# Kernel optimization log

Measured on AMD Instinct MI355X. Metric: run time of the kernel, lower is better.

## Reference

```python
import math
import jax
import jax.numpy as jnp
from jax import lax

D_MODEL = 2048
BATCH = 2
SEQ = 8192
DEPTH = 4

GRID_W = 64
CTX_LEN = 256
A_HEADS = 8
A_HEAD_DIM = 128
A_WIDTH = A_HEADS * A_HEAD_DIM
B_HEADS = 8
B_HEAD_DIM = 128
B_WIDTH = B_HEADS * B_HEAD_DIM
SHORT_CONV = 4
CHUNK = 64
RNN_WIDTH = D_MODEL
RNN_BLOCKS = 8
RNN_BLOCK = RNN_WIDTH // RNN_BLOCKS
RNN_CONV = 4
RG_C = 8.0
FFN_HIDDEN = ((8 * D_MODEL + 3 * 256 - 1) // (3 * 256)) * 256
N_EVEN = (DEPTH + 1) // 2
N_ODD = DEPTH // 2
DN_ALPHA = (2 * DEPTH) ** 0.25
DN_BETA = (8 * DEPTH) ** -0.25
EPS = 1e-6
EVEN_SPLIT_SIZES = (A_WIDTH, A_WIDTH, A_WIDTH, A_WIDTH, A_WIDTH, B_WIDTH, B_WIDTH, B_WIDTH, B_WIDTH, 2 * B_HEADS, 2 * B_HEADS)
EVEN_IN = 5 * A_WIDTH + 4 * B_WIDTH + 4 * B_HEADS


def _layer_norm(x, g, b):
    xf = x.astype(jnp.float32)
    mu = jnp.mean(xf, axis=-1, keepdims=True)
    var = jnp.mean(jnp.square(xf - mu), axis=-1, keepdims=True)
    return ((xf - mu) * lax.rsqrt(var + EPS) * g + b).astype(x.dtype)


def _rms_heads(o, w):
    of = o.astype(jnp.float32)
    of = of * lax.rsqrt(jnp.mean(jnp.square(of), axis=-1, keepdims=True) + EPS)
    return (of.reshape(o.shape[:2] + (-1,)) * w).astype(o.dtype)


def _l2norm(t):
    tf = t.astype(jnp.float32)
    return (tf * lax.rsqrt(jnp.sum(jnp.square(tf), axis=-1, keepdims=True) + EPS)).astype(t.dtype)


def _dwconv(x, w):
    k_w = w.shape[0]
    t_len = x.shape[1]
    left = k_w // 2
    xp = jnp.pad(x, ((0, 0), (left, k_w - 1 - left), (0, 0)))
    out = xp[:, 0:t_len] * w[0]
    for k in range(1, k_w):
        out = out + xp[:, k:k + t_len] * w[k]
    return out


def _split_cols(p, sizes):
    out, start = [], 0
    for s in sizes:
        out.append(p[..., start:start + s])
        start += s
    return out


def _to_chunks(t):
    bsz, t_len = t.shape[:2]
    t = t.reshape((bsz, t_len // CHUNK, CHUNK) + t.shape[2:])
    return jnp.swapaxes(jnp.moveaxis(t, 1, 0), 2, 3)


def _from_chunks(o):
    o = jnp.moveaxis(jnp.swapaxes(o, 2, 3), 0, 1)
    return o.reshape((o.shape[0], -1) + o.shape[3:])


def _hgrn2_scan(q, k, log_f, v, s0):
    dt = v.dtype
    q, k, log_f, v = (_to_chunks(t.astype(jnp.float32)) for t in (q, k, log_f, v))
    g_cum = jnp.cumsum(log_f, axis=-2)
    causal = jnp.tril(jnp.ones((CHUNK, CHUNK), dtype=bool))

    def step(s, inp):
        qc, kc, gc, vc = inp
        diff = gc[..., :, None, :] - gc[..., None, :, :]
        decay = jnp.exp(jnp.where(causal[:, :, None], diff, -jnp.inf))
        scores = jnp.einsum('bhtc,bhsc,bhtsc->bhts', qc, kc, decay)
        o = jnp.einsum('bhtc,bhcv->bhtv', qc * jnp.exp(gc), s) + jnp.einsum('bhts,bhsv->bhtv', scores, vc)
        g_last = gc[..., -1:, :]
        s = jnp.exp(g_last[..., 0, :])[..., None] * s + jnp.einsum('bhsc,bhsv->bhcv', kc * jnp.exp(g_last - gc), vc)
        return s, o

    s_final, o = lax.scan(step, s0, (q, k, g_cum, v))
    return _from_chunks(o).astype(dt), s_final


def _gdn_scan(q, k, v, g, beta, s0):
    dt = v.dtype
    dv = v.shape[-1]
    q, k, v, g, beta = (_to_chunks(t.astype(jnp.float32)) for t in (q, k, v, g, beta))
    g_cum = jnp.cumsum(g, axis=-1)
    causal = jnp.tril(jnp.ones((CHUNK, CHUNK), dtype=bool))
    strict = jnp.tril(jnp.ones((CHUNK, CHUNK), dtype=bool), -1)
    decay = jnp.exp(jnp.where(causal, g_cum[..., :, None] - g_cum[..., None, :], -jnp.inf))
    kb = k * beta[..., None]
    a_mat = jnp.where(strict, jnp.einsum('nbhtd,nbhsd->nbhts', kb, k) * decay, 0.0)
    rhs = jnp.concatenate([v * beta[..., None], kb * jnp.exp(g_cum)[..., None]], axis=-1)
    sol = lax.linalg.triangular_solve(jnp.eye(CHUNK, dtype=jnp.float32) + a_mat, rhs, left_side=True, lower=True)
    u, w = sol[..., :dv], sol[..., dv:]
    attn = jnp.einsum('nbhtd,nbhsd->nbhts', q, k) * decay

    def step(s, inp):
        qc, kc, gc, uc, wc, ac = inp
        v_new = uc - jnp.einsum('bhtc,bhcv->bhtv', wc, s)
        o = jnp.einsum('bhtc,bhcv->bhtv', qc * jnp.exp(gc)[..., None], s) + jnp.einsum('bhts,bhsv->bhtv', ac, v_new)
        g_last = gc[..., -1:]
        s = jnp.exp(g_last)[..., None] * s + jnp.einsum('bhsc,bhsv->bhcv', kc * jnp.exp(g_last - gc)[..., None], v_new)
        return s, o

    s_final, o = lax.scan(step, s0, (q, k, g_cum, u, w, attn))
    return _from_chunks(o).astype(dt), s_final


def _linear_scan(log_a, b, h0):
    dt = b.dtype
    a = jnp.exp(log_a.astype(jnp.float32))
    b = b.astype(jnp.float32)
    b = b.at[:, 0].add(a[:, 0] * h0)

    def combine(left, right):
        return left[0] * right[0], right[0] * left[1] + right[1]

    _, h = lax.associative_scan(combine, (a, b), axis=1)
    return h.astype(dt), h[:, -1]


def _bidir(scan_fn, ctx_fwd, ctx_bwd, lat_fwd, lat_bwd, s0):
    rev = lambda args: tuple(jnp.flip(t, axis=1) for t in args)
    oc_f, sc_f = scan_fn(*ctx_fwd, s0)
    ol_f, _ = scan_fn(*lat_fwd, sc_f)
    oc_b, sc_b = scan_fn(*rev(ctx_bwd), s0)
    ol_b, _ = scan_fn(*rev(lat_bwd), sc_b)
    return oc_f + jnp.flip(oc_b, axis=1), ol_f + jnp.flip(ol_b, axis=1)


def _even_prep(h, w_in, conv_w, a_log, dt_bias, lb):
    bsz, t_len = h.shape[:2]
    heads = lambda t, n: t.reshape(bsz, t_len, n, -1)
    aq, ai, af_fwd, af_bwd, ag, bq, bk, bv, bz, ba, bb = _split_cols(h @ w_in, EVEN_SPLIT_SIZES)
    a_q = heads(jax.nn.silu(aq), A_HEADS) * A_HEAD_DIM ** -0.5
    a_v = heads(ai, A_HEADS)
    hgrn = []
    for f_pre in (af_fwd, af_bwd):
        log_f = heads(jnp.log(lb + (1.0 - lb) * jax.nn.sigmoid(f_pre)), A_HEADS)
        hgrn.append((a_q, -jnp.expm1(log_f), log_f, a_v))
    qkv = jax.nn.silu(_dwconv(jnp.concatenate([bq, bk, bv], axis=-1), conv_w))
    bq, bk, bv = jnp.split(qkv, 3, axis=-1)
    b_q = _l2norm(heads(bq, B_HEADS)) * B_HEAD_DIM ** -0.5
    b_k = _l2norm(heads(bk, B_HEADS))
    b_v = heads(bv, B_HEADS)
    g = -jnp.exp(a_log) * jax.nn.softplus(ba.reshape(bsz, t_len, 2, B_HEADS) + dt_bias)
    beta = jax.nn.sigmoid(bb.reshape(bsz, t_len, 2, B_HEADS))
    gdn = [(b_q, b_k, b_v, g[:, :, d], beta[:, :, d]) for d in range(2)]
    return hgrn, gdn, ag, bz


def _even_mixer(hx, hc, w_in, conv_w, a_log, dt_bias, lb, norm_a, norm_b, w_out, need_ctx):
    bsz = hx.shape[0]
    hgrn_x, gdn_x, ag_x, bz_x = _even_prep(hx, w_in, conv_w, a_log, dt_bias, lb)
    hgrn_c, gdn_c, ag_c, bz_c = _even_prep(hc, w_in, conv_w, a_log, dt_bias, lb)
    s0_a = jnp.zeros((bsz, A_HEADS, A_HEAD_DIM, A_HEAD_DIM), jnp.float32)
    s0_b = jnp.zeros((bsz, B_HEADS, B_HEAD_DIM, B_HEAD_DIM), jnp.float32)
    oa_c, oa_x = _bidir(_hgrn2_scan, hgrn_c[0], hgrn_c[1], hgrn_x[0], hgrn_x[1], s0_a)
    ob_c, ob_x = _bidir(_gdn_scan, gdn_c[0], gdn_c[1], gdn_x[0], gdn_x[1], s0_b)

    def merge(oa, ob, ag, bz):
        ya = _rms_heads(oa, norm_a) * jax.nn.silu(ag)
        yb = _rms_heads(ob, norm_b) * jax.nn.silu(bz)
        return jnp.concatenate([ya, yb], axis=-1) @ w_out

    yx = merge(oa_x, ob_x, ag_x, bz_x)
    yc = merge(oa_c, ob_c, ag_c, bz_c) if need_ctx else None
    return yx, yc


def _odd_prep(h, w_in, conv_w, conv_b, gate_w, gate_b, lam):
    bsz, t_len = h.shape[:2]
    y_br, x_br = jnp.split(h @ w_in, 2, axis=-1)
    xc = _dwconv(x_br, conv_w) + conv_b
    gates = jnp.einsum('btnk,dgnkj->dgbtnj', xc.reshape(bsz, t_len, RNN_BLOCKS, RNN_BLOCK), gate_w)
    gates = gates.reshape(2, 2, bsz, t_len, RNN_WIDTH) + gate_b[:, :, None, None, :]
    r = jax.nn.sigmoid(gates[:, 0])
    i = jax.nn.sigmoid(gates[:, 1])
    log_a = -RG_C * r * jax.nn.softplus(-lam)[:, None, None, :]
    b = jnp.sqrt(-jnp.expm1(2.0 * log_a)) * (i * xc)
    return jax.nn.gelu(y_br), [(log_a[d], b[d]) for d in range(2)]


def _odd_mixer(hx, hc, w_in, conv_w, conv_b, gate_w, gate_b, lam, w_out, need_ctx):
    bsz, n_tok = hx.shape[:2]
    rows = n_tok // GRID_W
    hx_col = hx.reshape(bsz, rows, GRID_W, -1).transpose(0, 2, 1, 3).reshape(bsz, n_tok, -1)
    gx, dx = _odd_prep(hx_col, w_in, conv_w, conv_b, gate_w, gate_b, lam)
    gc, dc = _odd_prep(hc, w_in, conv_w, conv_b, gate_w, gate_b, lam)
    h0 = jnp.zeros((bsz, RNN_WIDTH), jnp.float32)
    rc, rx = _bidir(_linear_scan, dc[0], dc[1], dx[0], dx[1], h0)
    yx = ((gx * rx) @ w_out).reshape(bsz, GRID_W, rows, -1).transpose(0, 2, 1, 3).reshape(bsz, n_tok, -1)
    yc = (gc * rc) @ w_out if need_ctx else None
    return yx, yc


def _ffn(h, w_gu, w_down):
    gte, up = jnp.split(h @ w_gu, 2, axis=-1)
    return (jax.nn.silu(gte) * up) @ w_down


def _modulation(cond, w, b):
    return jnp.split(jax.nn.silu(cond) @ w + b, 6, axis=-1)


def setup_inputs(seed: int = 0) -> dict:
    key = jax.random.key(seed)
    ks = jax.random.split(key, 32)
    f32 = jnp.float32
    nrm = lambda i, shape, s: jax.random.normal(ks[i], shape, f32) * s
    a_log = jnp.log(jax.random.uniform(ks[20], (N_EVEN, 2, B_HEADS), f32, 1.0, 16.0))
    dt = jnp.exp(jax.random.uniform(ks[21], (N_EVEN, 2, B_HEADS), f32, math.log(1e-3), math.log(1e-1)))
    dt_bias = dt + jnp.log(-jnp.expm1(-dt))
    a_pow = jax.random.uniform(ks[22], (N_ODD, 2, RNN_WIDTH), f32, 0.9, 0.999) ** (1.0 / RG_C)
    lam = jnp.log(a_pow) - jnp.log1p(-a_pow)
# ... rest of the reference not shown
```

## Files before the change

### kernel.hip

```cpp
#include <hip/hip_runtime.h>
#include <cstdio>
#include <cstdint>
#ifndef MK_ONE_LAUNCH
#define MK_ONE_LAUNCH 1
#endif
namespace pg8 {
#define PG8_LAS __attribute__((address_space(3)))
typedef unsigned short bf16_t;
typedef short bf16x8 __attribute__((ext_vector_type(8)));
typedef float f32x4 __attribute__((ext_vector_type(4)));
typedef unsigned u32x4 __attribute__((ext_vector_type(4)));
typedef unsigned u32x2 __attribute__((ext_vector_type(2)));
constexpr int BM = 256, BK = 64, HALF = 128, HTB = HALF * BK * 2  , STAGE_BYTES = 8 * HTB, NXCD = 8, WGM = 8;
__host__ __device__ __forceinline__ int lds_byte(int r, int c) { const int st = (r >> 4) * 2 + (c >> 5), rr = r & 15, cc = c & 31, ob = rr * 64 + cc * 2; return st * 1024 + (ob ^ (((ob >> 9) & 1) << 5)); }
__host__ __device__ __forceinline__ void stage_rc(int b, int& R, int& C) { const int st = b / 1024, sb = b % 1024, swz = sb ^ (((sb >> 9) & 1) << 5); R = (st >> 1) * 16 + swz / 64; C = (st & 1) * 32 + (swz % 64) / 2; }
__host__ __device__ __forceinline__ int perm32(int rho) { const int n = rho >> 4, i = rho & 15; return 8 * (i >> 2) + 4 * n + (i & 3); }

struct Unit { int pm, pn, ka; };
struct Gemm { const bf16_t* A; const bf16_t* Bt; int M, N, K, lda, ldb; };

struct StaticOrder {
    int nM, nN, nwg, G, c;
    __host__ __device__ void init(int M, int N, int G_, int c_) { nM = M / BM; nN = N / BM; nwg = nM * nN; G = G_; c = c_; }
    __host__ __device__ bool next(int i, Unit& u) const {
// ... 468 lines not shown
#pragma unroll
    for (int j = 0; j < 4; ++j) { const int n = (lane >> 3) + 8 * j; const LAS float* s = scr + (8 * c) * 33 + n;
        u32x4 o; o.x = pk2(s[0 * 33], s[1 * 33]); o.y = pk2(s[2 * 33], s[3 * 33]); o.z = pk2(s[4 * 33], s[5 * 33]); o.w = pk2(s[6 * 33], s[7 * 33]);
        *(u32x4*)(WT + (size_t)(n0 + n) * K + k0 + 8 * c) = o; }
    LDS_WAIT(); asm volatile("" ::: "memory");
}
__device__ __forceinline__ void gemv_item(const Args& a, int gi, int lane, float* PART) {
    const int l = gi / 384, c48 = (gi >> 3) % 48, kp = gi & 7, col = c48 * 256 + lane * 4;
    const float* W = a.in[4] + ((size_t)l * D + kp * 256) * 12288 + col;
    const float* c0 = a.in[1] + kp * 256; const float* c1 = c0 + D; const float* c2 = a.in[3] + kp * 256;
    f32x4 s0 = {0.f, 0.f, 0.f, 0.f}, s1 = s0, s2 = s0;
#pragma unroll 8
    for (int k = 0; k < 256; ++k) { const f32x4 w = *(const f32x4*)(W + (size_t)k * 12288); s0 += w * siluf(c0[k]); s1 += w * siluf(c1[k]); s2 += w * siluf(c2[k]); }
    float* p = PART + ((size_t)(kp * 4 + l) * 3) * 12288 + col;
    *(f32x4*)p = s0; *(f32x4*)(p + 12288) = s1; *(f32x4*)(p + 2 * 12288) = s2;
}
__device__ __forceinline__ void ph_prologue(Frame& F, const Args& a) {
    LAS float* scr = (LAS float*)(F.lds + RING_OFF + F.wave * 16384);
    unsigned char* ws = a.ws;
    constexpr int I_INE = (D / 64) * (NE_INP / 32), I_SQ = (D / 64) * (D / 32), I_INO = (D / 64) * (2 * D / 32), I_GATE = (256 / 64) * (8192 / 32), I_GU = (D / 64) * (2 * FF / 32), I_DN = (FF / 64) * (D / 32);
    constexpr int NGEMV = 4 * 48 * 8;
    constexpr int NITEMS = NGEMV + 2 * (I_INE + I_SQ + I_INO + I_GATE + I_SQ) + 4 * (I_GU + I_DN);
    for (int it = F.gw; it < NITEMS; it += F.NGW) {
        int r = it;
        if (r < NGEMV) { gemv_item(a, r, F.lane, (float*)(ws + WS_PART)); continue; } r -= NGEMV;
        bool done = false;
#pragma unroll 1
        for (int j = 0; j < 2 && !done; ++j) {
            if (r < I_INE) { tr_item<0>(a.in[10] + (size_t)j * D * NE_IN, NE_IN, D, (bf16*)(ws + WS_WINE + j * SZ_WINE), NE_INP, NE_IN, scr, r, F.lane); done = true; break; } r -= I_INE;
            if (r < I_SQ) { tr_item<0>(a.in[17] + (size_t)j * D * D, D, D, (bf16*)(ws + WS_WOUTE + j * SZ_WSQ), D, D, scr, r, F.lane); done = true; break; } r -= I_SQ;
            if (r < I_INO) { tr_item<0>(a.in[18] + (size_t)j * D * 2 * D, 2 * D, D, (bf16*)(ws + WS_WINO + j * SZ_WINO), 2 * D, 2 * D, scr, r, F.lane); done = true; break; } r -= I_INO;
            if (r < I_GATE) { tr_item<2>(a.in[21] + (size_t)j * 4 * 8 * 256 * 256, 256, 256, (bf16*)(ws + WS_WGATE + j * SZ_WGATE), 8192, 8192, scr, r, F.lane); done = true; break; } r -= I_GATE;
            if (r < I_SQ) { tr_item<0>(a.in[24] + (size_t)j * D * D, D, D, (bf16*)(ws + WS_WOUTO + j * SZ_WSQ), D, D, scr, r, F.lane); done = true; break; } r -= I_SQ;
        }
        if (done) continue;
#pragma unroll 1
        for (int l = 0; l < 4; ++l) {
            if (r < I_GU) { tr_item<1>(a.in[8] + (size_t)l * D * 2 * FF, 2 * FF, D, (bf16*)(ws + WS_WGU + l * SZ_WGU), 2 * FF, 2 * FF, scr, r, F.lane); break; } r -= I_GU;
            if (r < I_DN) { tr_item<0>(a.in[9] + (size_t)l * FF * D, D, FF, (bf16*)(ws + WS_WDN + l * SZ_WDN), D, D, scr, r, F.lane); break; } r -= I_DN;
        }
    }
}
__device__ __forceinline__ void ph_modreduce(Frame& F, const Args& a) {
    float* MOD = (float*)(a.ws + WS_MOD); const float* PART = (const float*)(a.ws + WS_PART); float* LB = (float*)(a.ws + WS_LB);
    const int gt = blockIdx.x * NTHREADS + F.tid, NT = F.G * NTHREADS;
    for (int i = gt; i < 4 * 3 * 12288; i += NT) { const int l = i / 36864, n = i % 12288; float s = a.in[5][l * 12288 + n];
#pragma unroll
        for (int kp = 0; kp < 8; ++kp) s += PART[(size_t)kp * 147456 + i];
        MOD[i] = s; }
    for (int i = gt; i < 2048; i += NT) { const int c = i & 1023; LB[i] = i < 1024 ? 0.f : sigm(a.in[14][1024 + c] - a.in[14][c]); }
}
__device__ __forceinline__ void store_hx(bf16* HX, int orow, const f32x4 (&v)[8], const float* sh, const float* sc, int lane) {
    unsigned long long* o8 = (unsigned long long*)(HX + (size_t)orow * D) + lane;
#pragma unroll
    for (int j = 0; j < 8; ++j) { const f32x4 s = *(const f32x4*)(sc + 4 * (lane + 64 * j)), h = *(const f32x4*)(sh + 4 * (lane + 64 * j)); const f32x4 y = v[j] * (s + 1.0f) + h;
        o8[64 * j] = (unsigned long long)pk2(y[0], y[1]) | ((unsigned long long)pk2(y[2], y[3]) << 32); }
}
__device__ __forceinline__ void ph_mod0(Frame& F, const Args& a) {
    const float* MOD = (const float*)(a.ws + WS_MOD); bf16* HX = (bf16*)(a.ws + WS_HX);
    for (int row = F.gw; row < M; row += F.NGW) {
        const float* p = row < MX ? a.in[0] + (size_t)row * D : a.in[2] + (size_t)(row - MX) * D; f32x4 v[8];
#pragma unroll
        for (int j = 0; j < 8; ++j) v[j] = *(const f32x4*)(p + 4 * (F.lane + 64 * j));
        const float* md = MOD + (size_t)mod_index(row) * 12288;
        store_hx(HX, row, v, md, md + D, F.lane);
    }
}
__device__ __forceinline__ void ph_ln(Frame& F, float* buf, int nrows, const float* g, const float* b, float* dout, bf16* HX, const float* modsh, const float* modsc, int permute) {
    for (int row = F.gw; row < nrows; row += F.NGW) {
        float* p = buf + (size_t)row * D; f32x4 v[8]; float s = 0.f;
#pragma unroll
        for (int j = 0; j < 8; ++j) { v[j] = *(const f32x4*)(p + 4 * (F.lane + 64 * j)); s += (v[j][0] + v[j][1]) + (v[j][2] + v[j][3]); }
        const float mean = wave_sum(s) * (1.f / D); float q = 0.f;
#pragma unroll
        for (int j = 0; j < 8; ++j) { v[j] = v[j] - mean; q += (v[j][0] * v[j][0] + v[j][1] * v[j][1]) + (v[j][2] * v[j][2] + v[j][3] * v[j][3]); }
        const float rstd = 1.f / sqrtf(wave_sum(q) * (1.f / D) + LN_EPS);
        float* o = dout ? dout + (size_t)row * D : p;
#pragma unroll
        for (int j = 0; j < 8; ++j) { const f32x4 gg = *(const f32x4*)(g + 4 * (F.lane + 64 * j)), bb = *(const f32x4*)(b + 4 * (F.lane + 64 * j)); v[j] = v[j] * rstd * gg + bb; *(f32x4*)(o + 4 * (F.lane + 64 * j)) = v[j]; }
        if (HX) { const int mi = mod_index(row); store_hx(HX, permute ? perm_row(row) : row, v, modsh + (size_t)mi * 12288, modsc + (size_t)mi * 12288, F.lane); }
    }
}
__device__ __forceinline__ void seg_bounds(int r, int& lo, int& hi) { if (r < MX) { lo = r & ~(SEQ - 1); hi = lo + SEQ; } else { lo = MX + ((r - MX) & ~(CTXL - 1)); hi = lo + CTXL; } }
__device__ __forceinline__ void ph_gdn_prep(Frame& F, const Args& a, int j) {
    const bf16* QKVB = (const bf16*)(a.ws + WS_QKVB); bf16* QB = (bf16*)(a.ws + WS_QB); bf16* KB = (bf16*)(a.ws + WS_KB); bf16* VB = (bf16*)(a.ws + WS_VB);
    const float* cw = a.in[11] + (size_t)j * 4 * 3072;
    for (int row = F.gw; row < M; row += F.NGW) {
        int lo, hi; seg_bounds(row, lo, hi);
#pragma unroll 2
        for (int it = 0; it < 24; ++it) { const int s = it >> 3, h = it & 7, ch = s * 1024 + h * 128 + F.lane * 2; float y0 = 0.f, y1 = 0.f;
#pragma unroll
            for (int k = 0; k < 4; ++k) { const int rr = row + k - 2; if (rr >= lo && rr < hi) { const unsigned x = *(const unsigned*)(QKVB + (size_t)rr * 3072 + ch); y0 += cw[k * 3072 + ch] * bflo(x); y1 += cw[k * 3072 + ch + 1] * bfhi(x); } }
            y0 = siluf(y0); y1 = siluf(y1);
            if (s < 2) { const float sc = rsqrtf(wave_sum(y0 * y0 + y1 * y1) + 1e-6f) * (s == 0 ? QSCALE : 1.f); y0 *= sc; y1 *= sc; }
            bf16* dst = s == 0 ? QB : (s == 1 ? KB : VB);
            *(unsigned*)(dst + (size_t)row * AW + h * 128 + F.lane * 2) = pk2(y0, y1); }
    }
}
__device__ __forceinline__ void ph_merge(Frame& F, const Args& a, int j) {
    const bf16* OA = (const bf16*)(a.ws + WS_OA); const bf16* OB = (const bf16*)(a.ws + WS_OB); const bf16* GA = (const bf16*)(a.ws + WS_GA); const bf16* ZB = (const bf16*)(a.ws + WS_ZB);
    bf16* MIX = (bf16*)(a.ws + WS_MIX); const float* na = a.in[15] + (size_t)j * AW; const float* nb = a.in[16] + (size_t)j * AW;
    for (int row = F.gw; row < M; row += F.NGW) {
#pragma unroll 2
        for (int it = 0; it < 16; ++it) { const int part = it >> 3, c = (it & 7) * 128 + F.lane * 2; const bf16* O = part ? OB : OA; const size_t o = (size_t)row * AW + c;
            const unsigned x0 = *(const unsigned*)(O + o), x1 = *(const unsigned*)(O + (size_t)M * AW + o), gg = *(const unsigned*)((part ? ZB : GA) + o);
            float y0 = bflo(x0) + bflo(x1), y1 = bfhi(x0) + bfhi(x1);
            const float sc = rsqrtf(wave_sum(y0 * y0 + y1 * y1) * (1.f / 128.f) + 1e-6f); const float* nw = part ? nb : na;
            y0 = y0 * sc * nw[c] * bflo(gg); y1 = y1 * sc * nw[c + 1] * bfhi(gg);
            *(unsigned*)(MIX + (size_t)row * D + part * AW + c) = pk2(y0, y1); }
    }
}
__device__ __forceinline__ void ph_odd_conv(Frame& F, const Args& a, int j) {
    const bf16* XBR = (const bf16*)(a.ws + WS_XBR); bf16* XC = (bf16*)(a.ws + WS_XC); const float* cw = a.in[19] + (size_t)j * 4 * D; const float* cb = a.in[20] + (size_t)j * D;
    for (int row = F.gw; row < M; row += F.NGW) {
        int lo, hi; seg_bounds(row, lo, hi);
#pragma unroll 2
        for (int it = 0; it < 16; ++it) { const int ch = it * 128 + F.lane * 2; float y0 = cb[ch], y1 = cb[ch + 1];
#pragma unroll
            for (int k = 0; k < 4; ++k) { const int rr = row + k - 2; if (rr >= lo && rr < hi) { const unsigned x = *(const unsigned*)(XBR + (size_t)rr * D + ch); y0 += cw[k * D + ch] * bflo(x); y1 += cw[k * D + ch + 1] * bfhi(x); } }
            *(unsigned*)(XC + (size_t)row * D + ch) = pk2(y0, y1); }
    }
}
__device__ __forceinline__ void ph_odd_l1(Frame& F, const Args& a) {
    const unsigned* AB = (const unsigned*)(a.ws + WS_AB); float2* PH = (float2*)(a.ws + WS_R);
    for (int it = F.gw; it < 128 * 132; it += F.NGW) {
        const int cgp = it & 127, tc = it >> 7, c = cgp * 64 + F.lane, ch = c & 2047, d = (c >> 11) & 1, b = c >> 12;
        const unsigned* ab = AB + (size_t)d * M * D + ch; float P = 1.f, H = 0.f;
        const int row0 = seq_row(b, d, tc * 64), stp = d ? -1 : 1;
#pragma unroll 1
        for (int k0 = 0; k0 < 64; k0 += 16) { unsigned x[16];
#pragma unroll
            for (int k = 0; k < 16; ++k) x[k] = ab[(size_t)(row0 + stp * (k0 + k)) * D];
#pragma unroll
            for (int k = 0; k < 16; ++k) { const float al = __expf(bflo(x[k])); P *= al; H = al * H + bfhi(x[k]); } }
        PH[(size_t)tc * 8192 + c] = make_float2(P, H);
    }
}
__device__ __forceinline__ void ph_odd_l3(Frame& F, const Args& a) {
    const unsigned* AB = (const unsigned*)(a.ws + WS_AB); const float2* PH = (const float2*)(a.ws + WS_R); const bf16* GY = (const bf16*)(a.ws + WS_GY); bf16* MIX = (bf16*)(a.ws + WS_MIX);
    for (int it = F.gw; it < 64 * 132; it += F.NGW) {
        const int g64 = it & 63, jb = it >> 6, b = g64 >> 5, ch = (g64 & 31) * 64 + F.lane;
        const int row0 = jb < 4 ? MX + b * CTXL + jb * 64 : b * SEQ + (jb - 4) * 64;
        const int tcf = jb, tcb = jb < 4 ? 3 - jb : 4 + (131 - jb);
        const int cf = (b << 12) + ch, cb = (b << 12) + 2048 + ch;
        float hf = 0.f, hb = 0.f;
        for (int q = 0; q < tcf; ++q) { const float2 p = PH[(size_t)q * 8192 + cf]; hf = p.x * hf + p.y; }
        for (int q = 0; q < tcb; ++q) { const float2 p = PH[(size_t)q * 8192 + cb]; hb = p.x * hb + p.y; }
        const unsigned* ab0 = AB + (size_t)row0 * D + ch; const unsigned* ab1 = ab0 + (size_t)M * D;
        float hs[64];
#pragma unroll
        for (int k0 = 0; k0 < 64; k0 += 16) { unsigned x[16];
#pragma unroll
            for (int k = 0; k < 16; ++k) x[k] = ab0[(size_t)(k0 + k) * D];
#pragma unroll
            for (int k = 0; k < 16; ++k) { hf = __expf(bflo(x[k])) * hf + bfhi(x[k]); hs[k0 + k] = hf; } }
        const bf16* gy = GY + (size_t)row0 * D + ch; bf16* mx = MIX + (size_t)row0 * D + ch;
#pragma unroll
        for (int k0 = 48; k0 >= 0; k0 -= 16) { unsigned x[16]; bf16 gv[16];
#pragma unroll
            for (int k = 0; k < 16; ++k) { x[k] = ab1[(size_t)(k0 + k) * D]; gv[k] = gy[(size_t)(k0 + k) * D]; }
#pragma unroll
            for (int k = 15; k >= 0; --k) { hb = __expf(bflo(x[k])) * hb + bfhi(x[k]); mx[(size_t)(k0 + k) * D] = (bf16)f2bf(bf2f(gv[k]) * (hs[k0 + k] + hb)); } }
    }
}
__device__ __forceinline__ void hgrn_wave(int wi, int lane, const bf16* QA, const float* LF, const bf16* VA, bf16* OA) {
    const int chain = wi >> 3, cg = wi & 7, b = chain >> 4, h = (chain >> 1) & 7, dir = chain & 1, kq = lane >> 4, col = cg * 16 + (lane & 15);
    const float* lf = LF + (size_t)dir * M * AW + h * 128 + kq * 32; const bf16* qa = QA + h * 128 + kq * 32; const bf16* va = VA + h * 128 + col; bf16* oa = OA + (size_t)dir * M * AW + h * 128 + col;
    float S[32];
#pragma unroll
    for (int i = 0; i < 32; ++i) S[i] = 0.f;
    u32x4 qn[4]; f32x4 fn[8]; float vn; int rown = seq_row(b, dir, 0);
#pragma unroll
    for (int i = 0; i < 4; ++i) qn[i] = *(const u32x4*)(qa + (size_t)rown * AW + 8 * i);
#pragma unroll
    for (int i = 0; i < 8; ++i) fn[i] = *(const f32x4*)(lf + (size_t)rown * AW + 4 * i);
    vn = bf2f(va[(size_t)rown * AW]);
    for (int s = 0; s < CTXL + SEQ; ++s) {
        u32x4 qc[4]; f32x4 fc[8]; const float vc = vn; const int row = rown;
#pragma unroll
        for (int i = 0; i < 4; ++i) qc[i] = qn[i];
#pragma unroll
        for (int i = 0; i < 8; ++i) fc[i] = fn[i];
        if (s + 1 < CTXL + SEQ) { rown = seq_row(b, dir, s + 1);
#pragma unroll
            for (int i = 0; i < 4; ++i) qn[i] = *(const u32x4*)(qa + (size_t)rown * AW + 8 * i);
#pragma unroll
            for (int i = 0; i < 8; ++i) fn[i] = *(const f32x4*)(lf + (size_t)rown * AW + 4 * i);
            vn = bf2f(va[(size_t)rown * AW]); }
        float o = 0.f;
#pragma unroll
        for (int i = 0; i < 32; ++i) { const float f = __expf(fc[i >> 2][i & 3]); const unsigned qw = qc[i >> 3][(i >> 1) & 3]; const float q = (i & 1) ? bfhi(qw) : bflo(qw);
            S[i] = f * (S[i] - vc) + vc; o += S[i] * q; }
        o += __shfl_xor(o, 16); o += __shfl_xor(o, 32);
        if (kq == 0) oa[(size_t)row * AW] = (bf16)f2bf(o);
    }
}
__device__ __forceinline__ void gdn_wave(int wi, int lane, const bf16* QB, const bf16* KB, const bf16* VB, const float* GB, bf16* OB) {
    const int chain = wi >> 3, cg = wi & 7, b = chain >> 4, h = (chain >> 1) & 7, dir = chain & 1, kq = lane >> 4, col = cg * 16 + (lane & 15);
    const bf16* qb = QB + h * 128 + kq * 32; const bf16* kb = KB + h * 128 + kq * 32; const bf16* vb = VB + h * 128 + col; const float* gb = GB + dir * 8 + h; bf16* ob = OB + (size_t)dir * M * AW + h * 128 + col;
    float S[32];
#pragma unroll
    for (int i = 0; i < 32; ++i) S[i] = 0.f;
    u32x4 qn[4], kn[4]; float vn, gn, bn; int rown = seq_row(b, dir, 0);
// ... 197 lines not shown
#undef HG_STEP
#undef HG_TOUCH
}
struct GSet { bf16x8 w[4], q[4]; bf16x4 at; u32x2 u; float al; };
__device__ __forceinline__ void gdn_load(GSet& R, const unsigned char* rec, int vs, int lane) {
#pragma unroll
    for (int s = 0; s < 4; ++s) { R.w[s] = *(const bf16x8*)(rec + GW_OFF + (s * 64 + lane) * 16); R.q[s] = *(const bf16x8*)(rec + GQ_OFF + (s * 64 + lane) * 16); }
    R.at = *(const bf16x4*)(rec + GAT_OFF + lane * 8); R.u = *(const u32x2*)(rec + GU_OFF + (vs * 64 + lane) * 8); R.al = *(const float*)(rec + GAL_OFF);
}
__device__ __forceinline__ void gdn_s2(int chain, int vs, int lane, unsigned char* ws, LAS unsigned char* scr) {
    const int b = chain >> 4, h = (chain >> 1) & 7, dir = chain & 1, g = lane >> 4, stp = dir ? -1 : 1;
    bf16* ob = (bf16*)(ws + WS_OB) + (size_t)dir * M * AW + h * 128 + vs * 16 + (lane & 15);
    const unsigned char* recs = ws + WS_GREC + (size_t)chain * NCHUNK * GREC;
    f32x4 S[8]; bf16x8 Sb[4];
#pragma unroll
    for (int t = 0; t < 8; ++t) S[t] = (f32x4){0.f, 0.f, 0.f, 0.f};
#pragma unroll
    for (int s = 0; s < 4; ++s) Sb[s] = mk8(0u, 0u, 0u, 0u);
    GSet A, B; u32x2 Ob[4]; bf16x4 Kc[8];
    gdn_load(A, recs, vs, lane);
#pragma unroll
    for (int t = 0; t < 8; ++t) Kc[t] = *(const bf16x4*)(recs + GK_OFF + (t * 64 + lane) * 8);
#define GD_TOUCH(c_) do { const unsigned char* r_ = recs + (size_t)min((c_) + PFD, NCHUNK - 1) * GREC; \
        touch(r_ + lane * 128, r_ + 8192 + (lane < 32 ? lane * 128 : (lane < 36 ? 4096 + vs * 512 + (lane - 32) * 128 : 8192 + ((lane & 3) + ((lane >> 2) & 1)) * 128)), scr); } while (0)
#define GD_STEP(R, k_, cnext_) do { f32x4 WS_ = {0.f, 0.f, 0.f, 0.f}, O = {0.f, 0.f, 0.f, 0.f}; const unsigned char* rn_ = recs + (size_t)min((cnext_), NCHUNK - 1) * GREC; \
        _Pragma("unroll") for (int s = 0; s < 4; ++s) WS_ = MFMA32(R.w[s], Sb[s], WS_); \
        _Pragma("unroll") for (int s = 0; s < 4; ++s) O = MFMA32(R.q[s], Sb[s], O); \
        const bf16x4 Vn = mk4(cvtpk(bflo(R.u.x) - WS_[0], bfhi(R.u.x) - WS_[1]), cvtpk(bflo(R.u.y) - WS_[2], bfhi(R.u.y) - WS_[3])); \
        O = MFMA16(R.at, Vn, O); \
        _Pragma("unroll") for (int t = 0; t < 8; ++t) { S[t] = S[t] * R.al; S[t] = MFMA16(Kc[t], Vn, S[t]); Kc[t] = *(const bf16x4*)(rn_ + GK_OFF + (t * 64 + lane) * 8); } \
        _Pragma("unroll") for (int s = 0; s < 4; ++s) Sb[s] = mk8(cvtpk(S[2 * s][0], S[2 * s][1]), cvtpk(S[2 * s][2], S[2 * s][3]), cvtpk(S[2 * s + 1][0], S[2 * s + 1][1]), cvtpk(S[2 * s + 1][2], S[2 * s + 1][3])); \
        Ob[k_] = (u32x2){cvtpk(O[0], O[1]), cvtpk(O[2], O[3])}; } while (0)
#pragma unroll 1
    for (int c8 = 0; c8 < NCHUNK; c8 += 4) {
#pragma unroll
        for (int k = 0; k < 4; k += 2) { const int ci = c8 + k;
            GD_TOUCH(ci);
            gdn_load(B, recs + (size_t)(ci + 1) * GREC, vs, lane);
            GD_STEP(A, k, ci + 1);
            GD_TOUCH(ci + 1);
            gdn_load(A, recs + (size_t)min(ci + 2, NCHUNK - 1) * GREC, vs, lane);
            GD_STEP(B, k + 1, ci + 2); }
#pragma unroll
        for (int k = 0; k < 4; ++k) { const int row0 = seq_row(b, dir, (c8 + k) * 16) + stp * 4 * g;
            ob[(size_t)row0 * AW] = (bf16)(Ob[k].x & 0xffffu); ob[(size_t)(row0 + stp) * AW] = (bf16)(Ob[k].x >> 16); ob[(size_t)(row0 + 2 * stp) * AW] = (bf16)(Ob[k].y & 0xffffu); ob[(size_t)(row0 + 3 * stp) * AW] = (bf16)(Ob[k].y >> 16); }
    }
#undef GD_STEP
#undef GD_TOUCH
}
__device__ __forceinline__ void ph_even_s2(Frame& F, const Args& a) {
    if (F.wave >= 2) return;
    const int bx = blockIdx.x, vcu = (F.G % 8 == 0) ? (bx % 8) * (F.G / 8) + bx / 8 : bx;
    LAS unsigned char* scr = F.lds + RING_OFF + F.wave * 2048;
    for (int tp = vcu; tp < 256; tp += F.G) { const int task = 2 * tp + F.wave, mixer = task >> 8, chain = (task >> 3) & 31, vs = task & 7;
#if defined(EXP_A)
        if (mixer == 0) gdn_wave(task & 255, F.lane, (const bf16*)(a.ws + WS_QB), (const bf16*)(a.ws + WS_KB), (const bf16*)(a.ws + WS_VB), (const float*)(a.ws + WS_GB), (bf16*)(a.ws + WS_OB));
        else hgrn_s2(chain, vs, F.lane, a.ws, scr);
#elif defined(EXP_B)
        if (mixer == 0) gdn_s2(chain, vs, F.lane, a.ws, scr);
        else hgrn_wave(task & 255, F.lane, (const bf16*)(a.ws + WS_QA), (const float*)(a.ws + WS_LF), (const bf16*)(a.ws + WS_VA), (bf16*)(a.ws + WS_OA));
#else
        if (mixer == 0) gdn_s2(chain, vs, F.lane, a.ws, scr); else hgrn_s2(chain, vs, F.lane, a.ws, scr);
#endif
    }
}
constexpr int N_PHASES = 3 + 10 * DEPTH;
__host__ __device__ constexpr bool phase_used(int ph) { return true; }

__global__ void __launch_bounds__(NTHREADS, 2) fwd(Args args) {
    extern __shared__ __attribute__((aligned(16))) unsigned char lds[];
    Frame F;
    F.lds = (LAS unsigned char*)lds; F.tid = threadIdx.x; F.lane = F.tid & 63; F.wave = __builtin_amdgcn_readfirstlane(F.tid >> 6);
    F.G = gridDim.x; F.gw = F.wave * F.G + blockIdx.x; F.NGW = F.G * NWAVES;
    for (int u = F.tid; u < (LDS_BYTES - LDSCTL_OFF) / 4; u += NTHREADS) ((LAS unsigned*)(F.lds + LDSCTL_OFF))[u] = 0u;
    __syncthreads();
    const int lo = args.ph_lo, hi = args.ph_hi; const bool multi = (hi - lo) > 1;
    unsigned char* ws = args.ws;
    XcdBarrier bar; bar.bar = (unsigned*)(ws + WS_CTL) + CW_BAR; bar.x = 0; bar.st = nullptr;
    if (multi) bar = xcd_barrier_post((unsigned*)(ws + WS_CTL) + CW_BAR, (volatile LAS unsigned*)(F.lds + MISC_OFF) + 8);
#ifndef PH_SITES
#define PH_SITES 0x3ffff
#endif
#define SITE(n) ((PH_SITES >> (n)) & 1)
#define IN(k) (lo <= (k) && (k) < hi)
#define LAUNDER() do { asm volatile("" : "+v"(F.tid), "+v"(F.lane)); } while (0)
#define SEAM() do { if (multi) xcd_barrier(bar); } while (0)
    bf16* HX = (bf16*)(ws + WS_HX); bf16* MIX = (bf16*)(ws + WS_MIX); float* XA = (float*)(ws + WS_XA); float* Z = (float*)(ws + WS_Z); bf16* ACT = (bf16*)(ws + WS_ACT);
    LAS unsigned char* ring = F.lds + RING_OFF;

    if (SITE(0) && IN(0)) { LAUNDER(); ph_prologue(F, args); SEAM(); }
    if (SITE(1) && IN(1)) { LAUNDER(); ph_modreduce(F, args); SEAM(); }
    if (SITE(2) && IN(2)) { LAUNDER(); ph_mod0(F, args); SEAM(); }
#pragma unroll 1
    for (int l = 0; l < DEPTH; ++l) {
        const int base = 3 + 10 * l, j = l >> 1; const bool last = (l == DEPTH - 1); const int Mo = last ? MX : M;
        const float* MODL = (const float*)(ws + WS_MOD) + (size_t)l * 3 * 12288;
        if ((l & 1) == 0) {
            if (SITE(3) && IN(base + 0)) {
                pg8::Gemm g{HX, (const bf16*)(ws + WS_WINE + j * SZ_WINE), M, NE_INP, D, D, D}; pg8::StaticOrder S; S.init(M, NE_INP, F.G, (int)blockIdx.x);
                EpiEven1 E{(bf16*)(ws + WS_QA), (bf16*)(ws + WS_VA), (bf16*)(ws + WS_GA), (bf16*)(ws + WS_ZB), (bf16*)(ws + WS_QKVB), (float*)(ws + WS_LF), (float*)(ws + WS_GB),
                           (const float*)(ws + WS_LB) + j * AW, args.in[12] + j * 16, args.in[13] + j * 16};
                pg8::gemm_phase<EpiEven1, pg8::StaticOrder, true, true>(ring, g, S, E); SEAM(); }
            if (SITE(4) && IN(base + 1)) { LAUNDER(); ph_gdn_prep(F, args, j); SEAM(); }
            if (SITE(5) && IN(base + 2)) { LAUNDER(); ph_even_s1(F, args); SEAM(); }
            if (SITE(17) && IN(base + 3)) { LAUNDER(); ph_even_s2(F, args); SEAM(); }
            if (SITE(6) && IN(base + 4)) { LAUNDER(); ph_merge(F, args, j); SEAM(); }
        } else {
            if (SITE(7) && IN(base + 0)) {
                pg8::Gemm g{HX, (const bf16*)(ws + WS_WINO + j * SZ_WINO), M, 2 * D, D, D, D}; pg8::StaticOrder S; S.init(M, 2 * D, F.G, (int)blockIdx.x);
                EpiOdd1 E{(bf16*)(ws + WS_GY), (bf16*)(ws + WS_XBR)};
                pg8::gemm_phase<EpiOdd1, pg8::StaticOrder, true, true>(ring, g, S, E); SEAM(); }
            if (SITE(8) && IN(base + 1)) { LAUNDER(); ph_odd_conv(F, args, j); SEAM(); }
            if (SITE(9) && IN(base + 2)) {
                pg8::Gemm g{(const bf16*)(ws + WS_XC), (const bf16*)(ws + WS_WGATE + j * SZ_WGATE), M, 8192, 256, D, 256}; pg8::GateOrder S; S.init(M, F.G, (int)blockIdx.x);
                EpiGates E{(const bf16*)(ws + WS_XC), (unsigned*)(ws + WS_AB), args.in[22] + (size_t)j * 4 * D, args.in[23] + (size_t)j * 2 * D};
                pg8::gemm_phase<EpiGates, pg8::GateOrder, true, true>(ring, g, S, E); SEAM(); }
            if (SITE(10) && IN(base + 3)) { LAUNDER(); ph_odd_l1(F, args); SEAM(); }
            if (SITE(11) && IN(base + 4)) { LAUNDER(); ph_odd_l3(F, args); SEAM(); }
        }
        if (SITE(12) && IN(base + 5)) {
            pg8::Gemm g{MIX, (const bf16*)((l & 1) ? ws + WS_WOUTO + j * SZ_WSQ : ws + WS_WOUTE + j * SZ_WSQ), Mo, D, D, D, D}; pg8::StaticOrder S; S.init(Mo, D, F.G, (int)blockIdx.x);
            EpiResid E{l == 0 ? args.in[0] : XA, l == 0 ? args.in[2] : XA + (size_t)MX * D, Z, MODL + 2 * D, l & 1};
            pg8::gemm_phase<EpiResid, pg8::StaticOrder, true, true>(ring, g, S, E); SEAM(); }
        if (SITE(13) && IN(base + 6)) { LAUNDER(); ph_ln(F, Z, Mo, args.in[6] + (size_t)(l * 2) * D, args.in[7] + (size_t)(l * 2) * D, nullptr, HX, MODL + 3 * D, MODL + 4 * D, 0); SEAM(); }
        if (SITE(14) && IN(base + 7)) {
            pg8::Gemm g{HX, (const bf16*)(ws + WS_WGU + l * SZ_WGU), Mo, 2 * FF, D, D, D}; pg8::StaticOrder S; S.init(Mo, 2 * FF, F.G, (int)blockIdx.x);
            EpiSwiGLU E{ACT};
            pg8::gemm_phase<EpiSwiGLU, pg8::StaticOrder, true, true>(ring, g, S, E); SEAM(); }
        if (SITE(15) && IN(base + 8)) {
            pg8::Gemm g{ACT, (const bf16*)(ws + WS_WDN + l * SZ_WDN), Mo, D, FF, FF, FF}; pg8::StaticOrder S; S.init(Mo, D, F.G, (int)blockIdx.x);
            EpiResid E{Z, Z + (size_t)MX * D, XA, MODL + 5 * D, 0};
            pg8::gemm_phase<EpiResid, pg8::StaticOrder, true, true>(ring, g, S, E); SEAM(); }
        if (SITE(16) && IN(base + 9)) {
            const float* g1 = args.in[6] + (size_t)(l * 2 + 1) * D; const float* b1 = args.in[7] + (size_t)(l * 2 + 1) * D;
            LAUNDER(); if (last) ph_ln(F, XA, MX, g1, b1, args.out, nullptr, nullptr, nullptr, 0);
            else { LAUNDER(); ph_ln(F, XA, M, g1, b1, nullptr, HX, MODL + 3 * 12288, MODL + 3 * 12288 + D, (l + 1) & 1); SEAM(); } }
    }
#undef IN
#undef SEAM
}

extern "C" void kernel_launch(void* const* d_in, const int* in_sizes, int n_in, void* d_out, int out_size, void* d_ws, size_t ws_size, hipStream_t stream) {
    static int grid = 0;
    if (grid == 0) {
        if (n_in != 25 || in_sizes[0] != MX * D || out_size != MX * D || ws_size < WS_END) { fprintf(stderr, "kernel_launch: unexpected shapes (n_in %d, in0 %d, out %d, ws %zu < %zu); nothing launched\n", n_in, n_in > 0 ? in_sizes[0] : -1, out_size, ws_size, (size_t)WS_END); grid = -1; return; }
        int dev = 0, cus = 0, per_cu = 0;
        if (hipGetDevice(&dev) != hipSuccess || hipDeviceGetAttribute(&cus, hipDeviceAttributeMultiprocessorCount, dev) != hipSuccess) { grid = -1; return; }
        if (hipFuncSetAttribute((const void*)fwd, hipFuncAttributeMaxDynamicSharedMemorySize, LDS_BYTES) != hipSuccess) { fprintf(stderr, "kernel_launch: hipFuncSetAttribute failed\n"); grid = -1; return; }
        if (hipOccupancyMaxActiveBlocksPerMultiprocessor(&per_cu, (const void*)fwd, NTHREADS, LDS_BYTES) != hipSuccess || per_cu < 1) { fprintf(stderr, "kernel_launch: occupancy query says %d\n", per_cu); }
        (void)hipGetLastError();
        grid = cus;
    }
    if (grid < 0) return;
    if (hipMemsetAsync((char*)d_ws + WS_CTL, 0, CTL_ZERO_BYTES, stream) != hipSuccess) return;
    Args a{};
    for (int i = 0; i < 25; ++i) a.in[i] = (const float*)d_in[i];
    a.out = (float*)d_out; a.ws = (unsigned char*)d_ws;
#if MK_ONE_LAUNCH
    a.ph_lo = 0; a.ph_hi = N_PHASES;
    hipLaunchKernelGGL(fwd, dim3(grid), dim3(NTHREADS), LDS_BYTES, stream, a);
#else
    for (int ph = 0; ph < N_PHASES; ++ph) { if (!phase_used(ph)) continue; a.ph_lo = ph; a.ph_hi = ph + 1;
        hipLaunchKernelGGL(fwd, dim3(grid), dim3(NTHREADS), LDS_BYTES, stream, a); }
#endif
}
```

Before: 11.96 ms.

## Tile depthwise conv phases over 16-row strips and vectorize merge with 16-lane reductions

The GDN-prep and odd-layer short convolutions become one templated phase. Each wave handles a 16-row strip across 512 channels, loads 19 input rows once into registers and reuses them for all four taps, and uses 128-bit loads and stores. This replaces the earlier per-row, 2-channel-per-lane loop that re-read neighbouring rows and conv weights. The merge phase also switches to 8 channels per lane with a 16-lane shuffle reduction per 128-wide head instead of full-wave reductions. A PROBE_MASK repeat macro is added for timing experiments but defaults to a single repetition.

```diff
diff --git a/kernel.hip b/kernel.hip
--- a/kernel.hip
+++ b/kernel.hip
@@ -574,43 +574,69 @@
     }
 }
 __device__ __forceinline__ void seg_bounds(int r, int& lo, int& hi) { if (r < MX) { lo = r & ~(SEQ - 1); hi = lo + SEQ; } else { lo = MX + ((r - MX) & ~(CTXL - 1)); hi = lo + CTXL; } }
-__device__ __forceinline__ void ph_gdn_prep(Frame& F, const Args& a, int j) {
-    const bf16* QKVB = (const bf16*)(a.ws + WS_QKVB); bf16* QB = (bf16*)(a.ws + WS_QB); bf16* KB = (bf16*)(a.ws + WS_KB); bf16* VB = (bf16*)(a.ws + WS_VB);
-    const float* cw = a.in[11] + (size_t)j * 4 * 3072;
+__device__ __forceinline__ float row16_sum(float v) { v += __shfl_xor(v, 1); v += __shfl_xor(v, 2); v += __shfl_xor(v, 4); v += __shfl_xor(v, 8); return v; }
+template <int MODE> __device__ __forceinline__ void ph_conv(Frame& F, const Args& a, int j) {
+    constexpr int NG = MODE == 0 ? 6 : 4, LDI = MODE == 0 ? 3072 : D;
+    const bf16* X = (const bf16*)(a.ws + (MODE == 0 ? WS_QKVB : WS_XBR));
+    const float* cw = MODE == 0 ? a.in[11] + (size_t)j * 4 * 3072 : a.in[19] + (size_t)j * 4 * D;
+    for (int it = F.gw; it < (M / 16) * NG; it += F.NGW) {
+        const int si = it / NG, kg = it - si * NG, r0 = si * 16, ch = kg * 512 + 8 * F.lane;
+        int lo, hi; seg_bounds(r0, lo, hi);
+        float w[4][8];
+#pragma unroll
+        for (int k = 0; k < 4; ++k) { const f32x4 w0 = *(const f32x4*)(cw + k * LDI + ch), w1 = *(const f32x4*)(cw + k * LDI + ch + 4);
+#pragma unroll
+            for (int c = 0; c < 4; ++c) { w[k][c] = w0[c]; w[k][4 + c] = w1[c]; } }
+        float bias[8];
+#pragma unroll
+        for (int c = 0; c < 8; ++c) bias[c] = 0.f;
+        if (MODE == 1) { const float* cb = a.in[20] + (size_t)j * D + ch; const f32x4 b0 = *(const f32x4*)cb, b1 = *(const f32x4*)(cb + 4);
+#pragma unroll
+            for (int c = 0; c < 4; ++c) { bias[c] = b0[c]; bias[4 + c] = b1[c]; } }
+        u32x4 xr[19];
+#pragma unroll
+        for (int r = 0; r < 19; ++r) { const int rr = r0 + r - 2; xr[r] = (rr >= lo && rr < hi) ? *(const u32x4*)(X + (size_t)rr * LDI + ch) : (u32x4){0u, 0u, 0u, 0u}; }
+#pragma unroll
+        for (int r = 0; r < 16; ++r) { float y[8];
+#pragma unroll
+            for (int c = 0; c < 8; ++c) y[c] = bias[c];
+#pragma unroll
+            for (int k = 0; k < 4; ++k) { const u32x4 x = xr[r + k];
+#pragma unroll
+                for (int c = 0; c < 4; ++c) { y[2 * c] += w[k][2 * c] * bflo(x[c]); y[2 * c + 1] += w[k][2 * c + 1] * bfhi(x[c]); } }
+            const int row = r0 + r;
+            if (MODE == 0) {
+#pragma unroll
+                for (int c = 0; c < 8; ++c) y[c] = siluf(y[c]);
+                if (kg < 4) { float ss = 0.f;
+#pragma unroll
+                    for (int c = 0; c < 8; ++c) ss += y[c] * y[c];
+                    const float sc = rsqrtf(row16_sum(ss) + 1e-6f) * (kg < 2 ? QSCALE : 1.f);
+#pragma unroll
+                    for (int c = 0; c < 8; ++c) y[c] *= sc; }
+                bf16* dst = (bf16*)(a.ws + (kg < 2 ? WS_QB : (kg < 4 ? WS_KB : WS_VB))) + (size_t)row * AW + (kg & 1) * 512 + 8 * F.lane;
+                *(u32x4*)dst = (u32x4){pk2(y[0], y[1]), pk2(y[2], y[3]), pk2(y[4], y[5]), pk2(y[6], y[7])};
+            } else {
+                *(u32x4*)((bf16*)(a.ws + WS_XC) + (size_t)row * D + ch) = (u32x4){pk2(y[0], y[1]), pk2(y[2], y[3]), pk2(y[4], y[5]), pk2(y[6], y[7])};
+            } }
+    }
+}
+__device__ __forceinline__ void ph_merge(Frame& F, const Args& a, int j) {
+    bf16* MIX = (bf16*)(a.ws + WS_MIX);
     for (int row = F.gw; row < M; row += F.NGW) {
-        int lo, hi; seg_bounds(row, lo, hi);
-#pragma unroll 2
-        for (int it = 0; it < 24; ++it) { const int s = it >> 3, h = it & 7, ch = s * 1024 + h * 128 + F.lane * 2; float y0 = 0.f, y1 = 0.f;
-#pragma unroll
-            for (int k = 0; k < 4; ++k) { const int rr = row + k - 2; if (rr >= lo && rr < hi) { const unsigned x = *(const unsigned*)(QKVB + (size_t)rr * 3072 + ch); y0 += cw[k * 3072 + ch] * bflo(x); y1 += cw[k * 3072 + ch + 1] * bfhi(x); } }
-            y0 = siluf(y0); y1 = siluf(y1);
-            if (s < 2) { const float sc = rsqrtf(wave_sum(y0 * y0 + y1 * y1) + 1e-6f) * (s == 0 ? QSCALE : 1.f); y0 *= sc; y1 *= sc; }
-            bf16* dst = s == 0 ? QB : (s == 1 ? KB : VB);
-            *(unsigned*)(dst + (size_t)row * AW + h * 128 + F.lane * 2) = pk2(y0, y1); }
-    }
-}
-__device__ __forceinline__ void ph_merge(Frame& F, const Args& a, int j) {
-    const bf16* OA = (const bf16*)(a.ws + WS_OA); const bf16* OB = (const bf16*)(a.ws + WS_OB); const bf16* GA = (const bf16*)(a.ws + WS_GA); const bf16* ZB = (const bf16*)(a.ws + WS_ZB);
-    bf16* MIX = (bf16*)(a.ws + WS_MIX); const float* na = a.in[15] + (size_t)j * AW; const float* nb = a.in[16] + (size_t)j * AW;
-    for (int row = F.gw; row < M; row += F.NGW) {
-#pragma unroll 2
-        for (int it = 0; it < 16; ++it) { const int part = it >> 3, c = (it & 7) * 128 + F.lane * 2; const bf16* O = part ? OB : OA; const size_t o = (size_t)row * AW + c;
-            const unsigned x0 = *(const unsigned*)(O + o), x1 = *(const unsigned*)(O + (size_t)M * AW + o), gg = *(const unsigned*)((part ? ZB : GA) + o);
-            float y0 = bflo(x0) + bflo(x1), y1 = bfhi(x0) + bfhi(x1);
-            const float sc = rsqrtf(wave_sum(y0 * y0 + y1 * y1) * (1.f / 128.f) + 1e-6f); const float* nw = part ? nb : na;
-            y0 = y0 * sc * nw[c] * bflo(gg); y1 = y1 * sc * nw[c + 1] * bfhi(gg);
-            *(unsigned*)(MIX + (size_t)row * D + part * AW + c) = pk2(y0, y1); }
-    }
-}
-__device__ __forceinline__ void ph_odd_conv(Frame& F, const Args& a, int j) {
-    const bf16* XBR = (const bf16*)(a.ws + WS_XBR); bf16* XC = (bf16*)(a.ws + WS_XC); const float* cw = a.in[19] + (size_t)j * 4 * D; const float* cb = a.in[20] + (size_t)j * D;
-    for (int row = F.gw; row < M; row += F.NGW) {
-        int lo, hi; seg_bounds(row, lo, hi);
-#pragma unroll 2
-        for (int it = 0; it < 16; ++it) { const int ch = it * 128 + F.lane * 2; float y0 = cb[ch], y1 = cb[ch + 1];
-#pragma unroll
-            for (int k = 0; k < 4; ++k) { const int rr = row + k - 2; if (rr >= lo && rr < hi) { const unsigned x = *(const unsigned*)(XBR + (size_t)rr * D + ch); y0 += cw[k * D + ch] * bflo(x); y1 += cw[k * D + ch + 1] * bfhi(x); } }
-            *(unsigned*)(XC + (size_t)row * D + ch) = pk2(y0, y1); }
+        u32x4 o0[4], o1[4], gg[4];
+#pragma unroll
+        for (int q = 0; q < 4; ++q) { const int part = q >> 1, c = (q & 1) * 512 + 8 * F.lane; const bf16* O = (const bf16*)(a.ws + (part ? WS_OB : WS_OA)); const size_t o = (size_t)row * AW + c;
+            o0[q] = *(const u32x4*)(O + o); o1[q] = *(const u32x4*)(O + (size_t)M * AW + o); gg[q] = *(const u32x4*)((const bf16*)(a.ws + (part ? WS_ZB : WS_GA)) + o); }
+#pragma unroll
+        for (int q = 0; q < 4; ++q) { const int part = q >> 1, c = (q & 1) * 512 + 8 * F.lane; const float* nw = (part ? a.in[16] : a.in[15]) + (size_t)j * AW + c;
+            const f32x4 n0 = *(const f32x4*)nw, n1 = *(const f32x4*)(nw + 4); float y[8]; float ss = 0.f;
+#pragma unroll
+            for (int k = 0; k < 4; ++k) { y[2 * k] = bflo(o0[q][k]) + bflo(o1[q][k]); y[2 * k + 1] = bfhi(o0[q][k]) + bfhi(o1[q][k]); ss += y[2 * k] * y[2 * k] + y[2 * k + 1] * y[2 * k + 1]; }
+            const float sc = rsqrtf(row16_sum(ss) * (1.f / 128.f) + 1e-6f);
+#pragma unroll
+            for (int k = 0; k < 4; ++k) { y[2 * k] *= sc * (k < 2 ? n0[2 * k] : n1[2 * k - 4]) * bflo(gg[q][k]); y[2 * k + 1] *= sc * (k < 2 ? n0[2 * k + 1] : n1[2 * k - 3]) * bfhi(gg[q][k]); }
+            *(u32x4*)(MIX + (size_t)row * D + part * AW + c) = (u32x4){pk2(y[0], y[1]), pk2(y[2], y[3]), pk2(y[4], y[5]), pk2(y[6], y[7])}; }
     }
 }
 __device__ __forceinline__ void ph_odd_l1(Frame& F, const Args& a) {
@@ -974,55 +1000,59 @@
 #define PH_SITES 0x3ffff
 #endif
 #define SITE(n) ((PH_SITES >> (n)) & 1)
+#ifndef PROBE_MASK
+#define PROBE_MASK 0
+#endif
+#define REPS(n) (((PROBE_MASK >> (n)) & 1) ? 2 : 1)
 #define IN(k) (lo <= (k) && (k) < hi)
 #define LAUNDER() do { asm volatile("" : "+v"(F.tid), "+v"(F.lane)); } while (0)
 #define SEAM() do { if (multi) xcd_barrier(bar); } while (0)
     bf16* HX = (bf16*)(ws + WS_HX); bf16* MIX = (bf16*)(ws + WS_MIX); float* XA = (float*)(ws + WS_XA); float* Z = (float*)(ws + WS_Z); bf16* ACT = (bf16*)(ws + WS_ACT);
     LAS unsigned char* ring = F.lds + RING_OFF;
 
-    if (SITE(0) && IN(0)) { LAUNDER(); ph_prologue(F, args); SEAM(); }
-    if (SITE(1) && IN(1)) { LAUNDER(); ph_modreduce(F, args); SEAM(); }
-    if (SITE(2) && IN(2)) { LAUNDER(); ph_mod0(F, args); SEAM(); }
+    if (SITE(0) && IN(0)) { _Pragma("unroll 1") for (int rep_ = 0; rep_ < REPS(0); ++rep_) { LAUNDER(); ph_prologue(F, args); } SEAM(); }
+    if (SITE(1) && IN(1)) { _Pragma("unroll 1") for (int rep_ = 0; rep_ < REPS(1); ++rep_) { LAUNDER(); ph_modreduce(F, args); } SEAM(); }
+    if (SITE(2) && IN(2)) { _Pragma("unroll 1") for (int rep_ = 0; rep_ < REPS(2); ++rep_) { LAUNDER(); ph_mod0(F, args); } SEAM(); }
 #pragma unroll 1
     for (int l = 0; l < DEPTH; ++l) {
         const int base = 3 + 10 * l, j = l >> 1; const bool last = (l == DEPTH - 1); const int Mo = last ? MX : M;
         const float* MODL = (const float*)(ws + WS_MOD) + (size_t)l * 3 * 12288;
         if ((l & 1) == 0) {
-            if (SITE(3) && IN(base + 0)) {
+            if (SITE(3) && IN(base + 0)) { _Pragma("unroll 1") for (int rep_ = 0; rep_ < REPS(3); ++rep_) {
                 pg8::Gemm g{HX, (const bf16*)(ws + WS_WINE + j * SZ_WINE), M, NE_INP, D, D, D}; pg8::StaticOrder S; S.init(M, NE_INP, F.G, (int)blockIdx.x);
                 EpiEven1 E{(bf16*)(ws + WS_QA), (bf16*)(ws + WS_VA), (bf16*)(ws + WS_GA), (bf16*)(ws + WS_ZB), (bf16*)(ws + WS_QKVB), (float*)(ws + WS_LF), (float*)(ws + WS_GB),
                            (const float*)(ws + WS_LB) + j * AW, args.in[12] + j * 16, args.in[13] + j * 16};
-                pg8::gemm_phase<EpiEven1, pg8::StaticOrder, true, true>(ring, g, S, E); SEAM(); }
-            if (SITE(4) && IN(base + 1)) { LAUNDER(); ph_gdn_prep(F, args, j); SEAM(); }
-            if (SITE(5) && IN(base + 2)) { LAUNDER(); ph_even_s1(F, args); SEAM(); }
-            if (SITE(17) && IN(base + 3)) { LAUNDER(); ph_even_s2(F, args); SEAM(); }
-            if (SITE(6) && IN(base + 4)) { LAUNDER(); ph_merge(F, args, j); SEAM(); }
+                pg8::gemm_phase<EpiEven1, pg8::StaticOrder, true, true>(ring, g, S, E); } SEAM(); }
+            if (SITE(4) && IN(base + 1)) { _Pragma("unroll 1") for (int rep_ = 0; rep_ < REPS(4); ++rep_) { LAUNDER(); ph_conv<0>(F, args, j); } SEAM(); }
+            if (SITE(5) && IN(base + 2)) { _Pragma("unroll 1") for (int rep_ = 0; rep_ < REPS(5); ++rep_) { LAUNDER(); ph_even_s1(F, args); } SEAM(); }
+            if (SITE(17) && IN(base + 3)) { _Pragma("unroll 1") for (int rep_ = 0; rep_ < REPS(17); ++rep_) { LAUNDER(); ph_even_s2(F, args); } SEAM(); }
+            if (SITE(6) && IN(base + 4)) { _Pragma("unroll 1") for (int rep_ = 0; rep_ < REPS(6); ++rep_) { LAUNDER(); ph_merge(F, args, j); } SEAM(); }
         } else {
-            if (SITE(7) && IN(base + 0)) {
+            if (SITE(7) && IN(base + 0)) { _Pragma("unroll 1") for (int rep_ = 0; rep_ < REPS(7); ++rep_) {
                 pg8::Gemm g{HX, (const bf16*)(ws + WS_WINO + j * SZ_WINO), M, 2 * D, D, D, D}; pg8::StaticOrder S; S.init(M, 2 * D, F.G, (int)blockIdx.x);
                 EpiOdd1 E{(bf16*)(ws + WS_GY), (bf16*)(ws + WS_XBR)};
-                pg8::gemm_phase<EpiOdd1, pg8::StaticOrder, true, true>(ring, g, S, E); SEAM(); }
-            if (SITE(8) && IN(base + 1)) { LAUNDER(); ph_odd_conv(F, args, j); SEAM(); }
-            if (SITE(9) && IN(base + 2)) {
+                pg8::gemm_phase<EpiOdd1, pg8::StaticOrder, true, true>(ring, g, S, E); } SEAM(); }
+            if (SITE(8) && IN(base + 1)) { _Pragma("unroll 1") for (int rep_ = 0; rep_ < REPS(8); ++rep_) { LAUNDER(); ph_conv<1>(F, args, j); } SEAM(); }
+            if (SITE(9) && IN(base + 2)) { _Pragma("unroll 1") for (int rep_ = 0; rep_ < REPS(9); ++rep_) {
                 pg8::Gemm g{(const bf16*)(ws + WS_XC), (const bf16*)(ws + WS_WGATE + j * SZ_WGATE), M, 8192, 256, D, 256}; pg8::GateOrder S; S.init(M, F.G, (int)blockIdx.x);
                 EpiGates E{(const bf16*)(ws + WS_XC), (unsigned*)(ws + WS_AB), args.in[22] + (size_t)j * 4 * D, args.in[23] + (size_t)j * 2 * D};
-                pg8::gemm_phase<EpiGates, pg8::GateOrder, true, true>(ring, g, S, E); SEAM(); }
-            if (SITE(10) && IN(base + 3)) { LAUNDER(); ph_odd_l1(F, args); SEAM(); }
-            if (SITE(11) && IN(base + 4)) { LAUNDER(); ph_odd_l3(F, args); SEAM(); }
+                pg8::gemm_phase<EpiGates, pg8::GateOrder, true, true>(ring, g, S, E); } SEAM(); }
+            if (SITE(10) && IN(base + 3)) { _Pragma("unroll 1") for (int rep_ = 0; rep_ < REPS(10); ++rep_) { LAUNDER(); ph_odd_l1(F, args); } SEAM(); }
+            if (SITE(11) && IN(base + 4)) { _Pragma("unroll 1") for (int rep_ = 0; rep_ < REPS(11); ++rep_) { LAUNDER(); ph_odd_l3(F, args); } SEAM(); }
         }
-        if (SITE(12) && IN(base + 5)) {
+        if (SITE(12) && IN(base + 5)) { _Pragma("unroll 1") for (int rep_ = 0; rep_ < REPS(12); ++rep_) {
             pg8::Gemm g{MIX, (const bf16*)((l & 1) ? ws + WS_WOUTO + j * SZ_WSQ : ws + WS_WOUTE + j * SZ_WSQ), Mo, D, D, D, D}; pg8::StaticOrder S; S.init(Mo, D, F.G, (int)blockIdx.x);
             EpiResid E{l == 0 ? args.in[0] : XA, l == 0 ? args.in[2] : XA + (size_t)MX * D, Z, MODL + 2 * D, l & 1};
-            pg8::gemm_phase<EpiResid, pg8::StaticOrder, true, true>(ring, g, S, E); SEAM(); }
-        if (SITE(13) && IN(base + 6)) { LAUNDER(); ph_ln(F, Z, Mo, args.in[6] + (size_t)(l * 2) * D, args.in[7] + (size_t)(l * 2) * D, nullptr, HX, MODL + 3 * D, MODL + 4 * D, 0); SEAM(); }
-        if (SITE(14) && IN(base + 7)) {
+            pg8::gemm_phase<EpiResid, pg8::StaticOrder, true, true>(ring, g, S, E); } SEAM(); }
+        if (SITE(13) && IN(base + 6)) { _Pragma("unroll 1") for (int rep_ = 0; rep_ < REPS(13); ++rep_) { LAUNDER(); ph_ln(F, Z, Mo, args.in[6] + (size_t)(l * 2) * D, args.in[7] + (size_t)(l * 2) * D, nullptr, HX, MODL + 3 * D, MODL + 4 * D, 0); } SEAM(); }
+        if (SITE(14) && IN(base + 7)) { _Pragma("unroll 1") for (int rep_ = 0; rep_ < REPS(14); ++rep_) {
             pg8::Gemm g{HX, (const bf16*)(ws + WS_WGU + l * SZ_WGU), Mo, 2 * FF, D, D, D}; pg8::StaticOrder S; S.init(Mo, 2 * FF, F.G, (int)blockIdx.x);
             EpiSwiGLU E{ACT};
-            pg8::gemm_phase<EpiSwiGLU, pg8::StaticOrder, true, true>(ring, g, S, E); SEAM(); }
-        if (SITE(15) && IN(base + 8)) {
+            pg8::gemm_phase<EpiSwiGLU, pg8::StaticOrder, true, true>(ring, g, S, E); } SEAM(); }
+        if (SITE(15) && IN(base + 8)) { _Pragma("unroll 1") for (int rep_ = 0; rep_ < REPS(15); ++rep_) {
             pg8::Gemm g{ACT, (const bf16*)(ws + WS_WDN + l * SZ_WDN), Mo, D, FF, FF, FF}; pg8::StaticOrder S; S.init(Mo, D, F.G, (int)blockIdx.x);
             EpiResid E{Z, Z + (size_t)MX * D, XA, MODL + 5 * D, 0};
-            pg8::gemm_phase<EpiResid, pg8::StaticOrder, true, true>(ring, g, S, E); SEAM(); }
+            pg8::gemm_phase<EpiResid, pg8::StaticOrder, true, true>(ring, g, S, E); } SEAM(); }
         if (SITE(16) && IN(base + 9)) {
             const float* g1 = args.in[6] + (size_t)(l * 2 + 1) * D; const float* b1 = args.in[7] + (size_t)(l * 2 + 1) * D;
             LAUNDER(); if (last) ph_ln(F, XA, MX, g1, b1, args.out, nullptr, nullptr, nullptr, 0);
```

New measurement: 10.82 ms. -9.6%, faster.
